# Kernel optimization log

Hardware: AMD Instinct MI355X
Metric: run time of the kernel (lower is better)

## Reference

```python
"""Hybrid bidirectional encoder layer (parallel head groups, Hymba-style) applied to two request batches with shared weights.

Inputs:  x_prompt (BATCH, SEQ, D_MODEL), x_sample (DEC_BATCH, DEC_SEQ, D_MODEL), stacked per-layer weights (leading DEPTH axis).
Outputs: (y_prompt (BATCH, SEQ, D_MODEL), y_sample (DEC_BATCH, DEC_SEQ, D_MODEL)).

Per layer:
  h = RMSNorm(x); one combined input projection h @ w_in, columns partitioned between
    MLA group (q low-rank latent, kv low-rank latent, decoupled rotary key) and
    GLA group (q, k, v, low-rank decay gates fwd/bwd, output gate).
  MLA: bidirectional softmax attention over all positions (128-query blocks), rotary on decoupled dims.
  GLA: chunked gated linear attention, one scan per direction with separate decay gates, summed.
  concat(MLA heads, GLA heads) @ w_out -> RMSNorm -> residual add.
  squared-ReLU MLP with sandwich RMSNorms -> residual add.
"""
import jax, jax.numpy as jnp
from jax import lax
import numpy as np

D_MODEL = 2048
BATCH = 4
SEQ = 4096
DEPTH = 1
DEC_BATCH = 1
DEC_SEQ = 16384

MLA_HEADS = 8
QK_NOPE = 128
QK_ROPE = 64
V_HEAD = 128
Q_LORA = 512
KV_LORA = 512
ROPE_THETA = 10000.0
Q_BLOCK = 128
GLA_HEADS = 4
GLA_DK = 128
GLA_DV = 256
GLA_GATE_RANK = 16
GLA_GATE_NORM = 16.0
GLA_CHUNK = 64
D_FF = 4 * D_MODEL
MIX_WIDTH = MLA_HEADS * V_HEAD + GLA_HEADS * GLA_DV
EPS = 1e-6

IN_SPLITS = (Q_LORA, KV_LORA, QK_ROPE, GLA_HEADS * GLA_DK, GLA_HEADS * GLA_DK, GLA_HEADS * GLA_DV, GLA_GATE_RANK, GLA_GATE_RANK, GLA_HEADS * GLA_DV)
IN_WIDTH = sum(IN_SPLITS)


def rms_norm(x, w):
    xf = x.astype(jnp.float32)
    y = xf * lax.rsqrt(jnp.mean(xf * xf, axis=-1, keepdims=True) + EPS)
    return (y * w.astype(jnp.float32)).astype(x.dtype)


def rope_tables(L):
    inv = 1.0 / (ROPE_THETA ** (jnp.arange(0, QK_ROPE, 2, dtype=jnp.float32) / QK_ROPE))
    ang = jnp.arange(L, dtype=jnp.float32)[:, None] * inv[None, :]
    return jnp.cos(ang), jnp.sin(ang)


def apply_rope(x, cos, sin):
    xf = x.astype(jnp.float32)
    x1, x2 = xf[..., :QK_ROPE // 2], xf[..., QK_ROPE // 2:]
    return jnp.concatenate([x1 * cos - x2 * sin, x2 * cos + x1 * sin], axis=-1).astype(x.dtype)


def mla_attention(c_q, c_kv, k_rope, q_a_norm, w_q_b, kv_a_norm, w_kv_b):
    B, L, _ = c_q.shape
    cos, sin = rope_tables(L)
    q = (rms_norm(c_q, q_a_norm) @ w_q_b).reshape(B, L, MLA_HEADS, QK_NOPE + QK_ROPE)
    q_nope = q[..., :QK_NOPE]
    q_rope = apply_rope(q[..., QK_NOPE:], cos[:, None, :], sin[:, None, :])
    kv = (rms_norm(c_kv, kv_a_norm) @ w_kv_b).reshape(B, L, MLA_HEADS, QK_NOPE + V_HEAD)
    k_nope, v = kv[..., :QK_NOPE], kv[..., QK_NOPE:]
    k_pe = apply_rope(k_rope, cos, sin)
    scale = (QK_NOPE + QK_ROPE) ** -0.5
    nb = L // Q_BLOCK
    qn_blocks = q_nope.reshape(B, nb, Q_BLOCK, MLA_HEADS, QK_NOPE).transpose(1, 0, 2, 3, 4)
    qr_blocks = q_rope.reshape(B, nb, Q_BLOCK, MLA_HEADS, QK_ROPE).transpose(1, 0, 2, 3, 4)

    def attend(blk):
        qn, qr = blk
        s = jnp.einsum('bqhd,bkhd->bhqk', qn, k_nope) + jnp.einsum('bqhr,bkr->bhqk', qr, k_pe)
        p = jax.nn.softmax(s.astype(jnp.float32) * scale, axis=-1).astype(v.dtype)
        return jnp.einsum('bhqk,bkhd->bqhd', p, v)

    o = lax.map(attend, (qn_blocks, qr_blocks))
    return o.transpose(1, 0, 2, 3, 4).reshape(B, L, MLA_HEADS * V_HEAD)


def gla_scan(q, k, v, log_g):
    B, L, H, DK = q.shape
    DV = v.shape[-1]
    N = L // GLA_CHUNK

    def to_chunks(t):
        return t.reshape(B, N, GLA_CHUNK, H, t.shape[-1]).transpose(1, 0, 3, 2, 4)

    qc, kc, vc, gc = to_chunks(q), to_chunks(k), to_chunks(v), to_chunks(log_g)
    causal_in_chunk = jnp.tril(jnp.ones((GLA_CHUNK, GLA_CHUNK), dtype=bool))

    def step(S, xs):
        qi, ki, vi, gi = xs
        b = jnp.cumsum(gi, axis=2)
        b_last = b[:, :, -1:, :]
        q_dec = qi * jnp.exp(b)
        k_inv = ki * jnp.exp(-b)
        k_tail = ki * jnp.exp(b_last - b)
        a = jnp.where(causal_in_chunk, jnp.einsum('bhid,bhjd->bhij', q_dec, k_inv), 0.0)
        o = jnp.einsum('bhij,bhjv->bhiv', a, vi) + jnp.einsum('bhid,bhdv->bhiv', q_dec, S)
        S = S * jnp.exp(b_last)[:, :, 0, :, None] + jnp.einsum('bhjd,bhjv->bhdv', k_tail, vi)
        return S, o

    S0 = jnp.zeros((B, H, DK, DV), jnp.float32)
    _, o = lax.scan(step, S0, (qc, kc, vc, gc))
    return o.transpose(1, 0, 3, 2, 4).reshape(B, L, H, DV)


def gla_mixer(gq, gk, gv, gf, gb, og, w_gk_f, b_gk_f, w_gk_b, b_gk_b, gla_norm):
    B, L, _ = gq.shape
    f32 = jnp.float32
    qh = gq.astype(f32).reshape(B, L, GLA_HEADS, GLA_DK) * (GLA_DK ** -0.5)
    kh = gk.astype(f32).reshape(B, L, GLA_HEADS, GLA_DK)
    vh = gv.astype(f32).reshape(B, L, GLA_HEADS, GLA_DV)
    lg_f = (jax.nn.log_sigmoid((gf @ w_gk_f + b_gk_f).astype(f32)) / GLA_GATE_NORM).reshape(B, L, GLA_HEADS, GLA_DK)
    lg_b = (jax.nn.log_sigmoid((gb @ w_gk_b + b_gk_b).astype(f32)) / GLA_GATE_NORM).reshape(B, L, GLA_HEADS, GLA_DK)
    flip = lambda t: jnp.flip(t, axis=1)
    o = gla_scan(qh, kh, vh, lg_f) + flip(gla_scan(flip(qh), flip(kh), flip(vh), flip(lg_b)))
    o = rms_norm(o, gla_norm)
    o = o * jax.nn.silu(og.astype(f32)).reshape(B, L, GLA_HEADS, GLA_DV)
    return o.reshape(B, L, GLA_HEADS * GLA_DV).astype(gq.dtype)


def encoder_layer(x, w_in, q_a_norm, w_q_b, kv_a_norm, w_kv_b, w_gk_f, b_gk_f, w_gk_b, b_gk_b, gla_norm, w_out, pre_mix_norm, post_mix_norm, pre_mlp_norm, post_mlp_norm, w_up, w_down):
    split_points = np.cumsum(IN_SPLITS)[:-1].tolist()
    h = rms_norm(x, pre_mix_norm)
    c_q, c_kv, k_rope, gq, gk, gv, gf, gb, og = jnp.split(h @ w_in, split_points, axis=-1)
    mla_out = mla_attention(c_q, c_kv, k_rope, q_a_norm, w_q_b, kv_a_norm, w_kv_b)
    gla_out = gla_mixer(gq, gk, gv, gf, gb, og, w_gk_f, b_gk_f, w_gk_b, b_gk_b, gla_norm)
    mix = jnp.concatenate([mla_out, gla_out], axis=-1) @ w_out
    x = x + rms_norm(mix, post_mix_norm)
    h = rms_norm(x, pre_mlp_norm)
    f = jnp.square(jax.nn.relu(h @ w_up)) @ w_down
    return x + rms_norm(f, post_mlp_norm)


def trunk(x, w_in, q_a_norm, w_q_b, kv_a_norm, w_kv_b, w_gk_f, b_gk_f, w_gk_b, b_gk_b, gla_norm, w_out, pre_mix_norm, post_mix_norm, pre_mlp_norm, post_mlp_norm, w_up, w_down):
    for l in range(DEPTH):
        x = encoder_layer(x, w_in[l], q_a_norm[l], w_q_b[l], kv_a_norm[l], w_kv_b[l], w_gk_f[l], b_gk_f[l], w_gk_b[l], b_gk_b[l], gla_norm[l], w_out[l], pre_mix_norm[l], post_mix_norm[l], pre_mlp_norm[l], post_mlp_norm[l], w_up[l], w_down[l])
    return x


def setup_inputs(seed: int = 0) -> dict:
    key = jax.random.key(seed)
    ks = jax.random.split(key, 19)
    f32 = jnp.float32
    nrm = lambda k, shape, fan_in: jax.random.normal(k, shape, f32) * (fan_in ** -0.5)
    gain = lambda k, n: 1.0 + 0.02 * jax.random.normal(k, (DEPTH, n), f32)
    return {
        'x_prompt': jax.random.normal(ks[0], (BATCH, SEQ, D_MODEL), f32),
        'x_sample': jax.random.normal(ks[1], (DEC_BATCH, DEC_SEQ, D_MODEL), f32),
        'w_in': nrm(ks[2], (DEPTH, D_MODEL, IN_WIDTH), D_MODEL),
        'q_a_norm': gain(ks[3], Q_LORA),
        'w_q_b': nrm(ks[4], (DEPTH, Q_LORA, MLA_HEADS * (QK_NOPE + QK_ROPE)), Q_LORA),
        'kv_a_norm': gain(ks[5], KV_LORA),
        'w_kv_b': nrm(ks[6], (DEPTH, KV_LORA, MLA_HEADS * (QK_NOPE + V_HEAD)), KV_LORA),
        'w_gk_f': nrm(ks[7], (DEPTH, GLA_GATE_RANK, GLA_HEADS * GLA_DK), GLA_GATE_RANK),
        'b_gk_f': 0.1 * jax.random.normal(ks[8], (DEPTH, GLA_HEADS * GLA_DK), f32),
        'w_gk_b': nrm(ks[9], (DEPTH, GLA_GATE_RANK, GLA_HEADS * GLA_DK), GLA_GATE_RANK),
        'b_gk_b': 0.1 * jax.random.normal(ks[10], (DEPTH, GLA_HEADS * GLA_DK), f32),
        'gla_norm': gain(ks[11], GLA_DV),
        'w_out': nrm(ks[12], (DEPTH, MIX_WIDTH, D_MODEL), MIX_WIDTH),
        'pre_mix_norm': gain(ks[13], D_MODEL),
        'post_mix_norm': gain(ks[14], D_MODEL),
        'pre_mlp_norm': gain(ks[15], D_MODEL),
        'post_mlp_norm': gain(ks[16], D_MODEL),
        'w_up': nrm(ks[17], (DEPTH, D_MODEL, D_FF), D_MODEL),
        'w_down': nrm(ks[18], (DEPTH, D_FF, D_MODEL), D_FF),
    }


def reference(x_prompt, x_sample, w_in, q_a_norm, w_q_b, kv_a_norm, w_kv_b, w_gk_f, b_gk_f, w_gk_b, b_gk_b, gla_norm, w_out, pre_mix_norm, post_mix_norm, pre_mlp_norm, post_mlp_norm, w_up, w_down):
    y_prompt = trunk(x_prompt, w_in, q_a_norm, w_q_b, kv_a_norm, w_kv_b, w_gk_f, b_gk_f, w_gk_b, b_gk_b, gla_norm, w_out, pre_mix_norm, post_mix_norm, pre_mlp_norm, post_mlp_norm, w_up, w_down)
    y_sample = trunk(x_sample, w_in, q_a_norm, w_q_b, kv_a_norm, w_kv_b, w_gk_f, b_gk_f, w_gk_b, b_gk_b, gla_norm, w_out, pre_mix_norm, post_mix_norm, pre_mlp_norm, post_mlp_norm, w_up, w_down)
    return (y_prompt, y_sample)
```

## Files before the change

### kernel.hip

```cpp
#include <hip/hip_runtime.h>
#include <hip/hip_cooperative_groups.h>
#include <cstdio>
namespace cg = cooperative_groups;

#define DI __device__ __forceinline__
#define LAS __attribute__((address_space(3)))
typedef unsigned short bf16_t;
typedef short bf16x8 __attribute__((ext_vector_type(8)));
typedef short s16x4 __attribute__((ext_vector_type(4)));
typedef float f32x2 __attribute__((ext_vector_type(2)));
typedef float f32x4 __attribute__((ext_vector_type(4)));
typedef float f32x16 __attribute__((ext_vector_type(16)));
typedef unsigned u32x2 __attribute__((ext_vector_type(2)));
typedef unsigned u32x4 __attribute__((ext_vector_type(4)));
typedef __bf16 bfv2 __attribute__((ext_vector_type(2)));

constexpr int T = 32768, TP = 16384, DM = 2048, DFF = 8192;
constexpr float EPS = 1e-6f;
constexpr int NIN_PAD = 4352;
constexpr float QSCALE = 0.07216878364870323f * 1.4426950408889634f;
constexpr float GLA_QS = 0.08838834764831845f;

constexpr size_t MiB = 1u << 20;
constexpr size_t OFF_WIN = 0, OFF_WQB = 17 * MiB, OFF_WKVB = OFF_WQB + 3 * MiB / 2, OFF_WOUT = OFF_WKVB + 2 * MiB,
                 OFF_WUP = OFF_WOUT + 8 * MiB, OFF_WDOWN = OFF_WUP + 32 * MiB;
constexpr size_t OFF_RS0 = 93 * MiB, OFF_RS2 = OFF_RS0 + 128 * 1024, OFF_CTR = OFF_RS2 + 128 * 1024,
                 OFF_SSQA = 94 * MiB, OFF_SSQM = 96 * MiB, OFF_ROPE = 100 * MiB;
constexpr size_t OFF_PROJG = 104 * MiB;
constexpr size_t OFF_PROJS = 296 * MiB;
constexpr size_t OFF_PROJA = 312 * MiB;
constexpr size_t OFF_XB = 376 * MiB;
constexpr size_t OFF_KPE = 504 * MiB;
constexpr size_t OFF_MIX = 104 * MiB;
constexpr size_t OFF_U = 104 * MiB;
constexpr size_t WS_NEED = 512 * MiB;
constexpr size_t DO_Q = 0, DO_OF = 96 * MiB, DO_OB = 160 * MiB, DO_P1 = 224 * MiB, DO_LSE = 240 * MiB;

constexpr int LDS_BYTES = 157696 + 512;
constexpr int N_IDLE_LATE = 4 * 656;
constexpr int N_SSPLIT = 4, N_ATTQ = 64 + N_SSPLIT + 64;

struct Params {
  const float *x0, *x1, *w_in, *q_a_norm, *w_q_b, *kv_a_norm, *w_kv_b, *w_gk_f, *b_gk_f, *w_gk_b, *b_gk_b, *gla_norm, *w_out,
      *pre_mix, *post_mix, *pre_mlp, *post_mlp, *w_up, *w_down;
  char* out; char* ws;
};

__device__ const double ROPE_INV[32] = {
1.0, 0.7498942093324559, 0.5623413251903491, 0.4216965034285823,
0.31622776601683794, 0.23713737056616555, 0.1778279410038923, 0.1333521432163324,
0.1, 0.07498942093324558, 0.056234132519034905, 0.042169650342858224,
0.03162277660168379, 0.02371373705661655, 0.01778279410038923, 0.01333521432163324,
0.01, 0.007498942093324559, 0.005623413251903491, 0.004216965034285823,
0.00316227766016838, 0.0023713737056616554, 0.001778279410038923, 0.001333521432163324,
0.001, 0.0007498942093324559, 0.0005623413251903491, 0.0004216965034285823,
0.00031622776601683794, 0.00023713737056616554, 0.0001778279410038923, 0.0001333521432163324};

DI unsigned pk2(float a, float b) { f32x2 v = {a, b}; bfv2 r = __builtin_convertvector(v, bfv2); return __builtin_bit_cast(unsigned, r); }
DI float bflo(unsigned w) { return __uint_as_float(w << 16); }
DI float bfhi(unsigned w) { return __uint_as_float(w & 0xffff0000u); }
DI float bf2f(short h) { return __uint_as_float(((unsigned)(unsigned short)h) << 16); }
DI float wave_sum(float v) {
#pragma unroll
  for (int o = 32; o > 0; o >>= 1) v += __shfl_xor(v, o);
  return v;
}
DI int crow(int r, int hi) { return (r & 3) + 8 * (r >> 2) + 4 * hi; }
DI bf16x8 pack8(const f32x16& x, int s) {
  u32x4 w = {pk2(x[8 * s + 0], x[8 * s + 1]), pk2(x[8 * s + 2], x[8 * s + 3]), pk2(x[8 * s + 4], x[8 * s + 5]), pk2(x[8 * s + 6], x[8 * s + 7])};
  return __builtin_bit_cast(bf16x8, w);
}
#define MFMA32(a, b, c) __builtin_amdgcn_mfma_f32_32x32x16_bf16((a), (b), (c), 0, 0, 0)

DI int colmap_in(int n) {
  if (n < 1024) return n;
  if (n < 3072) return n + 64;
  if (n < 4096) return n + 96;
  if (n < 4160) { const int m = n - 4096; return 1024 + (m >> 1) + 32 * (m & 1); }
  if (n < 4192) return 3136 + (n - 4160);
  return -1;
}
DI int colmap_qb(int n) {
  if (n < 1024) return (n >> 7) * 192 + (n & 127);
  const int m = n - 1024, h = m >> 6, r = m & 63;
  return h * 192 + 128 + (r >> 1) + 32 * (r & 1);
}
template <int CM>
DI void convT_tile(const float* __restrict__ src, int ldsrc, const float* __restrict__ gain, bf16_t* __restrict__ dst, int K, int k0, int n0, float* tile) {
  const int tid = threadIdx.x;
  {
    const int nn = tid & 63, kk0 = tid >> 6;
    const int n = n0 + nn;
    const int sc = CM == 1 ? colmap_in(n) : (CM == 2 ? colmap_qb(n) : n);
#pragma unroll
    for (int r = 0; r < 8; ++r) {
      const int kk = kk0 + 8 * r;
      float v = 0.f;
      if (sc >= 0) { v = src[(size_t)(k0 + kk) * ldsrc + sc]; if (gain) v *= gain[k0 + kk]; }
      tile[kk * 65 + nn] = v;
    }
  }
  __syncthreads();
  {
    const int kk8 = (tid & 7) * 8, n2 = tid >> 3;
    float v[8];
#pragma unroll
    for (int j = 0; j < 8; ++j) v[j] = tile[(kk8 + j) * 65 + n2];
    u32x4 w = {pk2(v[0], v[1]), pk2(v[2], v[3]), pk2(v[4], v[5]), pk2(v[6], v[7])};
    *(u32x4*)(dst + (size_t)(n0 + n2) * K + k0 + kk8) = w;
  }
  __syncthreads();
}

template <int CM>
DI void convT_tile4(const float* __restrict__ src, int ldsrc, const float* __restrict__ gain, bf16_t* __restrict__ dst, int K, int k0, int n0, float* tile) {
  const int tid = threadIdx.x;
  const int nn = tid & 63, kk0 = tid >> 6;
  const int sc = CM == 1 ? colmap_in(n0 + nn) : (CM == 2 ? colmap_qb(n0 + nn) : n0 + nn);
  float v[4][8];
#pragma unroll
  for (int t = 0; t < 4; ++t)
#pragma unroll
    for (int r = 0; r < 8; ++r) v[t][r] = sc >= 0 ? __builtin_nontemporal_load(src + (size_t)(k0 + 64 * t + kk0 + 8 * r) * ldsrc + sc) : 0.f;
  if (gain) {
#pragma unroll
    for (int t = 0; t < 4; ++t)
#pragma unroll
      for (int r = 0; r < 8; ++r) v[t][r] *= gain[k0 + 64 * t + kk0 + 8 * r];
  }
  const int kk8 = (tid & 7) * 8, n2 = tid >> 3;
#pragma unroll
  for (int t = 0; t < 4; ++t) {
#pragma unroll
    for (int r = 0; r < 8; ++r) tile[(kk0 + 8 * r) * 65 + nn] = v[t][r];
    __syncthreads();
    float w[8];
#pragma unroll
    for (int j = 0; j < 8; ++j) w[j] = tile[(kk8 + j) * 65 + n2];
    u32x4 o = {pk2(w[0], w[1]), pk2(w[2], w[3]), pk2(w[4], w[5]), pk2(w[6], w[7])};
    *(u32x4*)(dst + (size_t)(n0 + n2) * K + k0 + 64 * t + kk8) = o;
    __syncthreads();
  }
}

DI void phase0(const Params& p, char* lds) {
  const int tid = threadIdx.x, lane = tid & 63;
  char* ws = p.ws;
  if (blockIdx.x == 0) { for (int i = tid; i < 544; i += 512) ((unsigned*)(ws + OFF_CTR))[i] = i == 512 ? (unsigned)N_IDLE_LATE : 0u; for (int i = tid; i < 3200; i += 512) ((unsigned*)(ws + OFF_CTR))[1024 + i] = 0u; }
  {
    f32x2* tab = (f32x2*)(ws + OFF_ROPE);
    for (int idx = blockIdx.x * 512 + tid; idx < 16384 * 32; idx += gridDim.x * 512) {
      const int pos = idx >> 5, i = idx & 31;
      const double ang = (double)pos * ROPE_INV[i];
      const double kq = __builtin_rint(ang * 0.6366197723675814);
      double r = ang - kq * 1.5707963267948966;
      r = r - kq * 6.123233995736766e-17;
      const double r2 = r * r;
      double sn = r * (1.0 + r2 * (-1.0 / 6 + r2 * (1.0 / 120 + r2 * (-1.0 / 5040 + r2 * (1.0 / 362880 + r2 * (-1.0 / 39916800 + r2 * (1.0 / 6227020800.0)))))));
      double cs = 1.0 + r2 * (-0.5 + r2 * (1.0 / 24 + r2 * (-1.0 / 720 + r2 * (1.0 / 40320 + r2 * (-1.0 / 3628800 + r2 * (1.0 / 479001600.0 + r2 * (-1.0 / 87178291200.0)))))));
      const int q = ((int)kq) & 3;
      double c, s;
// ... 130 lines not shown
      PG8_LDB(B1, 0, 1); PG8_STAGE(PG8_SB(0, 0), b2, voffB);
      PG8_BAR; PG8_WAIT_L(0); PG8_MMA(0, 1, At, B1); PG8_BAR;
      PG8_LDA(At, 0, 1); PG8_STAGE(PG8_SA(0, 0), a2, voffA);
      PG8_BAR; PG8_WAIT_L(0); PG8_MMA(1, 0, At, B0); PG8_BAR; PG8_SCHED;
      PG8_STAGE(PG8_SB(0, 1), b2 + hstepB, voffB);
      PG8_WAIT_V(6); PG8_BAR; PG8_MMA(1, 1, At, B1); PG8_BAR;
      PG8_LDB(B0, 1, 0); PG8_SCHED; PG8_LDA(At, 1, 0); PG8_STAGE(PG8_SA(0, 1), a2 + hstepA, voffA);
      PG8_WAIT_L(8); PG8_BAR; PG8_WAIT_L(0); PG8_MMA(0, 0, At, B0); PG8_BAR; PG8_SCHED;
      PG8_LDB(B1, 1, 1); PG8_STAGE(PG8_SB(1, 0), b3, voffB);
      PG8_BAR; PG8_WAIT_L(0); PG8_MMA(0, 1, At, B1); PG8_BAR;
      PG8_LDA(At, 1, 1); PG8_STAGE(PG8_SA(1, 0), a3, voffA);
      PG8_BAR; PG8_WAIT_L(0); PG8_MMA(1, 0, At, B0); PG8_BAR; PG8_SCHED;
      PG8_STAGE(PG8_SB(1, 1), b3 + hstepB, voffB);
      PG8_WAIT_V(6); PG8_BAR; PG8_MMA(1, 1, At, B1); PG8_BAR;
    }
    E(acc, cur, wr, wc, fr, fq);
    if (!has_next) break;
#pragma unroll
    for (int a = 0; a < 2; ++a)
#pragma unroll
      for (int b = 0; b < 2; ++b)
#pragma unroll
        for (int m = 0; m < 4; ++m)
#pragma unroll
          for (int n = 0; n < 2; ++n) acc[a][b][m][n] = (f32x4){0.f, 0.f, 0.f, 0.f};
    cur = nxt; cA = nA; cB = nB; ++ui;
  }
  PG8_WAIT_V(0);
  if (wr == 0) PG8_BAR;
  PG8_BAR;
#undef PG8_AK
#undef PG8_SA
#undef PG8_SB
#undef PG8_STAGE
#undef PG8_LDA
#undef PG8_LDB
#undef PG8_MMA
#undef PG8_WAIT_V
#undef PG8_WAIT_L
#undef PG8_BAR
#undef PG8_SCHED
}
}

enum { EP_IN = 0, EP_Q = 1, EP_KV = 2, EP_MIX = 3, EP_UP = 4, EP_DOWN = 5 };
template <int MODE> struct Epi {
  char* ws; char* dout; int rowbase;
  DI void operator()(const f32x4 (&acc)[2][2][4][2], const pg8::Unit& u, int wr, int wc, int fr, int fq) const {
    const int pn = u.pn;
    const int cl = wc * 32 + 8 * fq;
#pragma unroll
    for (int ai = 0; ai < 2; ++ai)
#pragma unroll
      for (int m = 0; m < 4; ++m) {
        const int row = u.pm * 256 + ai * 128 + wr * 64 + m * 16 + fr;
        const int grow = rowbase + row;
        float rs = 1.f;
        if (MODE == EP_IN) rs = ((const float*)(ws + OFF_RS0))[grow];
        if (MODE == EP_UP) rs = ((const float*)(ws + OFF_RS2))[grow];
        if (MODE == EP_Q || MODE == EP_KV) {
          const f32x4* sp = (const f32x4*)(ws + OFF_SSQA) + (size_t)grow * 4 + (MODE == EP_KV ? 2 : 0);
          const f32x4 s0 = sp[0], s1 = sp[1];
          const float ss = (s0[0] + s0[1]) + (s0[2] + s0[3]) + (s1[0] + s1[1]) + (s1[2] + s1[3]);
          rs = __builtin_amdgcn_rsqf(ss * (1.0f / 512) + EPS);
          if (MODE == EP_Q) rs *= QSCALE;
        }
        float ssq = 0.f;
#pragma unroll
        for (int bj = 0; bj < 2; ++bj) {
          f32x4 v0 = acc[ai][bj][m][0] * rs, v1 = acc[ai][bj][m][1] * rs;
          if (MODE == EP_IN || MODE == EP_MIX || MODE == EP_DOWN) {
#pragma unroll
            for (int j = 0; j < 4; ++j) ssq += v0[j] * v0[j] + v1[j] * v1[j];
          }
          if (MODE == EP_UP) {
#pragma unroll
            for (int j = 0; j < 4; ++j) { float a = fmaxf(v0[j], 0.f), b = fmaxf(v1[j], 0.f); v0[j] = a * a; v1[j] = b * b; }
          }
          bf16_t* dst;
          const int ct = bj * 128 + cl;
          if (MODE == EP_IN) {
            if (pn < 4) dst = (bf16_t*)(ws + OFF_PROJA) + (size_t)grow * 1024 + pn * 256 + ct;
            else if (pn < 16) dst = (bf16_t*)(ws + OFF_PROJG) + (size_t)grow * 3072 + (pn - 4) * 256 + ct;
            else if (ct < 64) {
              dst = (bf16_t*)(ws + OFF_KPE) + (size_t)grow * 64 + ct;
              const int pos = grow < TP ? (grow & 4095) : grow - TP;
              const f32x4* tb = (const f32x4*)((const f32x2*)(ws + OFF_ROPE) + pos * 32 + (ct >> 1));
              const f32x4 t0 = tb[0], t1 = tb[1];
              f32x4 o0, o1;
              o0[0] = v0[0] * t0[0] - v0[1] * t0[1]; o0[1] = v0[1] * t0[0] + v0[0] * t0[1];
              o0[2] = v0[2] * t0[2] - v0[3] * t0[3]; o0[3] = v0[3] * t0[2] + v0[2] * t0[3];
              o1[0] = v1[0] * t1[0] - v1[1] * t1[1]; o1[1] = v1[1] * t1[0] + v1[0] * t1[1];
              o1[2] = v1[2] * t1[2] - v1[3] * t1[3]; o1[3] = v1[3] * t1[2] + v1[2] * t1[3];
              v0 = o0; v1 = o1;
            }
            else dst = (bf16_t*)(ws + OFF_PROJS) + (size_t)grow * 256 + ct;
          } else if (MODE == EP_Q) {
            if (pn < 4) dst = (bf16_t*)(dout + DO_Q) + (size_t)grow * 1536 + (pn * 2 + bj) * 192 + cl;
            else {
              const int mm = (pn - 4) * 256 + ct, h = mm >> 6, r = mm & 63;
              dst = (bf16_t*)(dout + DO_Q) + (size_t)grow * 1536 + h * 192 + 128 + r;
              const int pos = grow < TP ? (grow & 4095) : grow - TP;
              const f32x4* tb = (const f32x4*)((const f32x2*)(ws + OFF_ROPE) + pos * 32 + (r >> 1));
              const f32x4 t0 = tb[0], t1 = tb[1];
              f32x4 o0, o1;
              o0[0] = v0[0] * t0[0] - v0[1] * t0[1]; o0[1] = v0[1] * t0[0] + v0[0] * t0[1];
              o0[2] = v0[2] * t0[2] - v0[3] * t0[3]; o0[3] = v0[3] * t0[2] + v0[2] * t0[3];
              o1[0] = v1[0] * t1[0] - v1[1] * t1[1]; o1[1] = v1[1] * t1[0] + v1[0] * t1[1];
              o1[2] = v1[2] * t1[2] - v1[3] * t1[3]; o1[3] = v1[3] * t1[2] + v1[2] * t1[3];
              v0 = o0; v1 = o1;
            }
          } else if (MODE == EP_KV) {
            dst = (bf16_t*)(ws + OFF_XB) + (size_t)grow * 2048 + pn * 256 + ct;
          } else if (MODE == EP_MIX) {
            dst = (bf16_t*)(ws + OFF_MIX) + (size_t)grow * 2048 + pn * 256 + ct;
          } else if (MODE == EP_UP) {
            dst = (bf16_t*)(ws + OFF_U) + (size_t)row * 8192 + pn * 256 + ct;
          } else {
            dst = (bf16_t*)dout + (size_t)grow * 4096 + pn * 256 + ct;
          }
          u32x4 w = {pk2(v0[0], v0[1]), pk2(v0[2], v0[3]), pk2(v1[0], v1[1]), pk2(v1[2], v1[3])};
          *(u32x4*)dst = w;
        }
        if (MODE == EP_IN || MODE == EP_MIX || MODE == EP_DOWN) {
          ssq += __shfl_xor(ssq, 16); ssq += __shfl_xor(ssq, 32);
          if (fq == 0) {
            if (MODE == EP_IN) { if (pn < 4) ((float*)(ws + OFF_SSQA))[(size_t)grow * 16 + pn * 4 + wc] = ssq; }
            else ((float*)(ws + OFF_SSQM))[(size_t)grow * 32 + pn * 4 + wc] = ssq;
          }
        }
      }
  }
};

template <int MODE>
DI void run_gemm(const Params& p, char* lds, const bf16_t* A, int lda, const bf16_t* Bt, int M, int N, int K, int rowbase, long segd = 0, int tsplit = 1 << 30) {
  pg8::Gemm g; g.A = A; g.Bt = Bt; g.M = M; g.N = N; g.K = K; g.lda = lda; g.segd = segd; g.tsplit = tsplit;
  pg8::StaticOrder S; S.init(M, N, gridDim.x, blockIdx.x, MODE == EP_UP ? 4 : pg8::WGM);
  Epi<MODE> E; E.ws = p.ws; E.dout = p.out; E.rowbase = rowbase;
  pg8::gemm_phase((LAS unsigned char*)lds, g, S, E);
}

constexpr int A_SHM_V = 64 * 128 * 2, A_SHM_K = 64 * 128 * 2, A_SHM_P = 64 * 64 * 2;
#define KSWZ(row, colB) ((row) * 256 + ((colB) ^ (((row) & 15) << 4)))
#define PSWZ(row, colB) ((row) * 128 + ((colB) ^ ((((row) >> 1) & 7) << 4)))
#define SBAR() __builtin_amdgcn_sched_barrier(0)
constexpr float ATH = 11.5f;
DI void a_partialSM(f32x16& p0, f32x16& p1, float& m_reg, float& mn, float& alpha) {
  float pmax = p0[0];
#pragma unroll
  for (int r = 1; r < 16; ++r) pmax = fmaxf(pmax, p0[r]);
#pragma unroll
  for (int r = 0; r < 16; ++r) pmax = fmaxf(pmax, p1[r]);
  { auto rr = __builtin_amdgcn_permlane32_swap(__float_as_uint(pmax), __float_as_uint(pmax), false, false);
    pmax = fmaxf(__uint_as_float(rr[0]), __uint_as_float(rr[1])); }
  if (__builtin_expect(__all(pmax - m_reg <= ATH), 1)) { mn = m_reg; alpha = 1.f; }
  else { mn = fmaxf(m_reg, pmax); alpha = __builtin_amdgcn_exp2f(m_reg - mn); m_reg = mn; }
#pragma unroll
  for (int r = 0; r < 16; ++r) p0[r] = p0[r] - mn;
#pragma unroll
  for (int r = 0; r < 16; ++r) p1[r] = p1[r] - mn;
#pragma unroll
  for (int r = 0; r < 16; ++r) p0[r] = __builtin_amdgcn_exp2f(p0[r]);
}
DI void a_finishSM(f32x16& p0, f32x16& p1, float alpha, float& l_reg, bf16x8& pa0, bf16x8& pa1, bf16x8& pa2, bf16x8& pa3) {
#pragma unroll
  for (int r = 0; r < 16; ++r) p1[r] = __builtin_amdgcn_exp2f(p1[r]);
  float ps = 0;
#pragma unroll
  for (int r = 0; r < 16; ++r) ps += p0[r];
#pragma unroll
  for (int r = 0; r < 16; ++r) ps += p1[r];
  { auto rr = __builtin_amdgcn_permlane32_swap(__float_as_uint(ps), __float_as_uint(ps), false, false);
    ps = __uint_as_float(rr[0]) + __uint_as_float(rr[1]); }
  l_reg = l_reg * alpha + ps;
#define PK4(P, BASE, OUT) do { unsigned a0 = pk2(P[BASE + 0], P[BASE + 1]), a1 = pk2(P[BASE + 2], P[BASE + 3]);   \
    unsigned b0 = pk2(P[BASE + 4], P[BASE + 5]), b1 = pk2(P[BASE + 6], P[BASE + 7]);                              \
    auto r0 = __builtin_amdgcn_permlane32_swap(a0, b0, false, false); auto r1 = __builtin_amdgcn_permlane32_swap(a1, b1, false, false); \
// ... 295 lines not shown
        const s16x4 l0 = tr_read<v_rd_off(0, 0, 0)>(vbase), h0 = tr_read<v_rd_off(0, 0, 1)>(vbase), l1 = tr_read<v_rd_off(0, 1, 0)>(vbase), h1 = tr_read<v_rd_off(0, 1, 1)>(vbase);
        const s16x4 l2 = tr_read<v_rd_off(0, 2, 0)>(vbase), h2 = tr_read<v_rd_off(0, 2, 1)>(vbase), l3 = tr_read<v_rd_off(0, 3, 0)>(vbase), h3 = tr_read<v_rd_off(0, 3, 1)>(vbase);
        asm volatile("s_waitcnt lgkmcnt(0)" ::: "memory"); SBAR();
        vb[0] = (bf16x8){l0[0], l0[1], l0[2], l0[3], h0[0], h0[1], h0[2], h0[3]};
        vb[1] = (bf16x8){l1[0], l1[1], l1[2], l1[3], h1[0], h1[1], h1[2], h1[3]};
        vb[2] = (bf16x8){l2[0], l2[1], l2[2], l2[3], h2[0], h2[1], h2[2], h2[3]};
        vb[3] = (bf16x8){l3[0], l3[1], l3[2], l3[3], h3[0], h3[1], h3[2], h3[3]};
      }
      const char* xa0 = lds + G_XS + r32 * KTS + hi * 16;
      const char* xa1 = lds + G_XS + (32 + r32) * KTS + hi * 16;
#pragma unroll
      for (int ks = 0; ks < 2; ++ks) O0 = MFMA32(*(const bf16x8*)(xa0 + ks * 32), vb[ks], O0);
#pragma unroll
      for (int ks = 0; ks < 4; ++ks) O1 = MFMA32(*(const bf16x8*)(xa1 + ks * 32), vb[ks], O1);
#pragma unroll
      for (int dkb = 0; dkb < 4; ++dkb) {
#pragma unroll
        for (int s = 0; s < 2; ++s) {
          const bf16x8 xs = pack8(S[dkb], s);
          const char* qa = lds + G_QD + r32 * QDS + (32 * dkb + 16 * s) * 2 + hi * 8;
          {
            const s16x4 lo = *(const s16x4*)(qa), hh = *(const s16x4*)(qa + 16);
            const bf16x8 pa = {lo[0], lo[1], lo[2], lo[3], hh[0], hh[1], hh[2], hh[3]};
            O0 = MFMA32(pa, xs, O0);
          }
          {
            const s16x4 lo = *(const s16x4*)(qa + 32 * QDS), hh = *(const s16x4*)(qa + 32 * QDS + 16);
            const bf16x8 pa = {lo[0], lo[1], lo[2], lo[3], hh[0], hh[1], hh[2], hh[3]};
            O1 = MFMA32(pa, xs, O1);
          }
        }
      }
      const float* dec = (const float*)(lds + G_DEC);
#pragma unroll
      for (int dkb = 0; dkb < 4; ++dkb) {
#pragma unroll
        for (int q4 = 0; q4 < 4; ++q4) {
          const f32x4 d0 = *(const f32x4*)(dec + 32 * dkb + 8 * q4 + 4 * hi);
#pragma unroll
          for (int j = 0; j < 4; ++j) S[dkb][4 * q4 + j] *= d0[j];
        }
        const char* ka = lds + G_KT + (32 * dkb + r32) * KTS + hi * 16;
#pragma unroll
        for (int ks = 0; ks < 4; ++ks) S[dkb] = MFMA32(*(const bf16x8*)(ka + ks * 32), vb[ks], S[dkb]);
      }
    }
    {
      char* ot = lds + G_OT + wid * 4096 + r32 * 2;
#pragma unroll
      for (int r = 0; r < 16; ++r) {
        const int i0 = crow(r, hi);
        *(short*)(ot + i0 * 64) = (short)(pk2(O0[r], O0[r]) & 0xffffu);
        *(short*)(ot + (32 + i0) * 64) = (short)(pk2(O1[r], O1[r]) & 0xffffu);
      }
    }
    }
  }
  if (act) { const int lane_v = lane; GFL_READ(); GFL_STORE(NC - 1); }
#undef GLOAD
#undef GFL_READ
#undef GFL_STORE
}

DI void phase_kpe(const Params& p) {
  const bf16_t* PS = (const bf16_t*)(p.ws + OFF_PROJS);
  unsigned* KPE = (unsigned*)(p.ws + OFF_KPE);
  const f32x2* tab = (const f32x2*)(p.ws + OFF_ROPE);
  for (int idx = blockIdx.x * 512 + threadIdx.x; idx < T * 32; idx += gridDim.x * 512) {
    const int tok = idx >> 5, i = idx & 31;
    const int pos = tok < TP ? (tok & 4095) : tok - TP;
    const float k1 = bf2f((short)PS[(size_t)tok * 256 + i]), k2 = bf2f((short)PS[(size_t)tok * 256 + 32 + i]);
    const f32x2 cs = tab[pos * 32 + i];
    KPE[idx] = pk2(k1 * cs[0] - k2 * cs[1], k2 * cs[0] + k1 * cs[1]);
  }
}
DI void phase_e0(const Params& p) {
  const int tid = threadIdx.x, lane = tid & 63;
  const bf16_t* PG = (const bf16_t*)(p.ws + OFF_PROJG);
  bf16_t* OF = (bf16_t*)(p.out + DO_OF); const bf16_t* OBk = (const bf16_t*)(p.out + DO_OB);
  const int gw = blockIdx.x * 8 + (tid >> 6), nw = gridDim.x * 8;
  float gn[16];
#pragma unroll
  for (int j = 0; j < 16; ++j) gn[j] = p.gla_norm[(lane & 15) * 16 + j];
  for (int row = gw; row < T; row += nw) {
    const u32x4* a = (const u32x4*)(OF + (size_t)row * 1024 + lane * 16);
    const u32x4* b = (const u32x4*)(OBk + (size_t)row * 1024 + lane * 16);
    const u32x4* gp = (const u32x4*)(PG + (size_t)row * 3072 + 2048 + lane * 16);
    float v[16], gg[16];
#pragma unroll
    for (int q = 0; q < 2; ++q) { const u32x4 x = __builtin_nontemporal_load(a + q), y = __builtin_nontemporal_load(b + q), z = __builtin_nontemporal_load(gp + q);
#pragma unroll
      for (int j = 0; j < 4; ++j) { v[q * 8 + 2 * j] = bflo(x[j]) + bflo(y[j]); v[q * 8 + 2 * j + 1] = bfhi(x[j]) + bfhi(y[j]);
        gg[q * 8 + 2 * j] = bflo(z[j]); gg[q * 8 + 2 * j + 1] = bfhi(z[j]); } }
    float ss = 0.f;
#pragma unroll
    for (int j = 0; j < 16; ++j) ss += v[j] * v[j];
    ss += __shfl_xor(ss, 1); ss += __shfl_xor(ss, 2); ss += __shfl_xor(ss, 4); ss += __shfl_xor(ss, 8);
    const float rs = __builtin_amdgcn_rsqf(ss * (1.0f / 256) + EPS);
    float o[16];
#pragma unroll
    for (int j = 0; j < 16; ++j) { const float s = gg[j] / (1.f + __expf(-gg[j])); o[j] = v[j] * rs * gn[j] * s; }
    u32x4 w0 = {pk2(o[0], o[1]), pk2(o[2], o[3]), pk2(o[4], o[5]), pk2(o[6], o[7])};
    u32x4 w1 = {pk2(o[8], o[9]), pk2(o[10], o[11]), pk2(o[12], o[13]), pk2(o[14], o[15])};
    u32x4* d = (u32x4*)(OF + (size_t)row * 1024 + lane * 16);
    d[0] = w0; d[1] = w1;
  }
}
DI void phase_combine(const Params& p) {
  const int tid = threadIdx.x, lane = tid & 63;
  bf16_t* MO = (bf16_t*)(p.ws + OFF_PROJA);
  const bf16_t* P1 = (const bf16_t*)(p.out + DO_P1);
  const float* L0 = (const float*)(p.out + DO_LSE); const float* L1 = L0 + 8 * N_SSPLIT * 256;
  const int gw = blockIdx.x * 8 + (tid >> 6), nw = gridDim.x * 8;
  for (int j = gw; j < 8 * N_SSPLIT * 256; j += nw) {
    const int si = j >> 8, h = si / N_SSPLIT, blk = 64 - N_SSPLIT + (si % N_SSPLIT);
    const long row = (long)TP + blk * 256 + (j & 255);
    const float l0 = L0[j], l1 = L1[j], m = fmaxf(l0, l1);
    const float w0 = __builtin_amdgcn_exp2f(l0 - m), w1 = __builtin_amdgcn_exp2f(l1 - m), inv = __builtin_amdgcn_rcpf(w0 + w1);
    unsigned* d = (unsigned*)(MO + row * 1024 + h * 128) + lane;
    const unsigned a = *d, b = ((const unsigned*)(P1 + (long)j * 1024))[lane];
    *d = pk2((w0 * bflo(a) + w1 * bflo(b)) * inv, (w0 * bfhi(a) + w1 * bfhi(b)) * inv);
  }
}
DI void phase_e1(const Params& p) {
  const int tid = threadIdx.x, lane = tid & 63;
  const bf16_t* MIX = (const bf16_t*)(p.ws + OFF_MIX);
  bf16_t* XB1 = (bf16_t*)(p.ws + OFF_XB);
  float* X1 = (float*)p.out; float* rs2 = (float*)(p.ws + OFF_RS2);
  const float* ssqm = (const float*)(p.ws + OFF_SSQM);
  const int gw = blockIdx.x * 8 + (tid >> 6), nw = gridDim.x * 8;
  f32x4 gv[8];
#pragma unroll
  for (int i = 0; i < 8; ++i) gv[i] = *(const f32x4*)(p.post_mix + (i * 64 + lane) * 4);
  for (int row0 = gw; row0 < T; row0 += 2 * nw) {
    const int row1 = row0 + nw;
    const float* src0 = row0 < TP ? p.x0 + (size_t)row0 * DM : p.x1 + (size_t)(row0 - TP) * DM;
    const float* src1 = row1 < TP ? p.x0 + (size_t)row1 * DM : p.x1 + (size_t)(row1 - TP) * DM;
    float sp0 = lane < 32 ? ssqm[(size_t)row0 * 32 + lane] : 0.f, sp1 = lane < 32 ? ssqm[(size_t)row1 * 32 + lane] : 0.f;
    f32x4 xa[8], xb[8]; u32x2 ma[8], mb[8];
#pragma unroll
    for (int i = 0; i < 8; ++i) { const int c = (i * 64 + lane) * 4;
      xa[i] = __builtin_nontemporal_load((const f32x4*)(src0 + c)); ma[i] = __builtin_nontemporal_load((const u32x2*)(MIX + (size_t)row0 * DM + c));
      xb[i] = __builtin_nontemporal_load((const f32x4*)(src1 + c)); mb[i] = __builtin_nontemporal_load((const u32x2*)(MIX + (size_t)row1 * DM + c)); }
    sp0 = wave_sum(sp0); sp1 = wave_sum(sp1);
    const float ra = __builtin_amdgcn_rsqf(sp0 * (1.0f / DM) + EPS), rb = __builtin_amdgcn_rsqf(sp1 * (1.0f / DM) + EPS);
    float sa = 0.f, sb = 0.f;
#pragma unroll
    for (int i = 0; i < 8; ++i) { const int c = (i * 64 + lane) * 4;
      f32x4 y, z;
      y[0] = xa[i][0] + bflo(ma[i][0]) * ra * gv[i][0]; y[1] = xa[i][1] + bfhi(ma[i][0]) * ra * gv[i][1];
      y[2] = xa[i][2] + bflo(ma[i][1]) * ra * gv[i][2]; y[3] = xa[i][3] + bfhi(ma[i][1]) * ra * gv[i][3];
      z[0] = xb[i][0] + bflo(mb[i][0]) * rb * gv[i][0]; z[1] = xb[i][1] + bfhi(mb[i][0]) * rb * gv[i][1];
      z[2] = xb[i][2] + bflo(mb[i][1]) * rb * gv[i][2]; z[3] = xb[i][3] + bfhi(mb[i][1]) * rb * gv[i][3];
      sa += y[0] * y[0] + y[1] * y[1] + y[2] * y[2] + y[3] * y[3];
      sb += z[0] * z[0] + z[1] * z[1] + z[2] * z[2] + z[3] * z[3];
      u32x2 w0 = {pk2(y[0], y[1]), pk2(y[2], y[3])}, w1 = {pk2(z[0], z[1]), pk2(z[2], z[3])};
      *(u32x2*)(XB1 + (size_t)row0 * DM + c) = w0; *(u32x2*)(XB1 + (size_t)row1 * DM + c) = w1; }
    sa = wave_sum(sa); sb = wave_sum(sb);
    if (lane == 0) { rs2[row0] = __builtin_amdgcn_rsqf(sa * (1.0f / DM) + EPS); rs2[row1] = __builtin_amdgcn_rsqf(sb * (1.0f / DM) + EPS); }
  }
}
DI void phase_e2(const Params& p) {
  const int tid = threadIdx.x, lane = tid & 63;
  const bf16_t* XB1 = (const bf16_t*)(p.ws + OFF_XB);
  float* OUT = (float*)p.out;
  const float* ssqm = (const float*)(p.ws + OFF_SSQM);
  const int gw = blockIdx.x * 8 + (tid >> 6), nw = gridDim.x * 8;
  f32x4 gv[8];
#pragma unroll
  for (int i = 0; i < 8; ++i) gv[i] = *(const f32x4*)(p.post_mlp + (i * 64 + lane) * 4);
  for (int row0 = gw; row0 < T; row0 += 2 * nw) {
    const int row1 = row0 + nw;
    float sp0 = lane < 32 ? ssqm[(size_t)row0 * 32 + lane] : 0.f, sp1 = lane < 32 ? ssqm[(size_t)row1 * 32 + lane] : 0.f;
    u32x2 xa[8], xb[8], fa[8], fb[8];
#pragma unroll
    for (int i = 0; i < 8; ++i) { const int c = (i * 64 + lane) * 4;
      xa[i] = __builtin_nontemporal_load((const u32x2*)(XB1 + (size_t)row0 * DM + c)); fa[i] = __builtin_nontemporal_load((const u32x2*)((const bf16_t*)(OUT + (size_t)row0 * DM) + c));
      xb[i] = __builtin_nontemporal_load((const u32x2*)(XB1 + (size_t)row1 * DM + c)); fb[i] = __builtin_nontemporal_load((const u32x2*)((const bf16_t*)(OUT + (size_t)row1 * DM) + c)); }
    sp0 = wave_sum(sp0); sp1 = wave_sum(sp1);
    const float ra = __builtin_amdgcn_rsqf(sp0 * (1.0f / DM) + EPS), rb = __builtin_amdgcn_rsqf(sp1 * (1.0f / DM) + EPS);
    f32x4 ya[8], yb[8];
#pragma unroll
    for (int i = 0; i < 8; ++i) {
      ya[i][0] = bflo(xa[i][0]) + bflo(fa[i][0]) * ra * gv[i][0]; ya[i][1] = bfhi(xa[i][0]) + bfhi(fa[i][0]) * ra * gv[i][1];
      ya[i][2] = bflo(xa[i][1]) + bflo(fa[i][1]) * ra * gv[i][2]; ya[i][3] = bfhi(xa[i][1]) + bfhi(fa[i][1]) * ra * gv[i][3];
      yb[i][0] = bflo(xb[i][0]) + bflo(fb[i][0]) * rb * gv[i][0]; yb[i][1] = bfhi(xb[i][0]) + bfhi(fb[i][0]) * rb * gv[i][1];
      yb[i][2] = bflo(xb[i][1]) + bflo(fb[i][1]) * rb * gv[i][2]; yb[i][3] = bfhi(xb[i][1]) + bfhi(fb[i][1]) * rb * gv[i][3]; }
    asm volatile("s_waitcnt vmcnt(0)" ::: "memory");
// ... 19 lines not shown
      __syncthreads();
      const int v = *sh;
      if (v >= 6) break;
#ifndef NO_GLA
      gla_task(p, v < 2 ? 2 * y + v : 16 + 4 * y + (v - 2), lds);
#endif
    }
  }
  for (int d = 0; d < 8; ++d) {
    const int y = (xcd + d) & 7;
    for (;;) {
      __syncthreads();
      if (threadIdx.x == 0) *sh = (int)atomicAdd(ctr + 256 + 32 * y, 1u);
      __syncthreads();
      const int v = *sh;
      if (v >= N_ATTQ) break;
      int seqstart, len, blk, kbeg = 0; float* lse = nullptr; const int h = y;
      bf16_t* ob = nullptr;
      if (v < 64 - N_SSPLIT) { seqstart = TP; len = 16384; blk = v; }
      else if (v < 64 + N_SSPLIT) {
        const int w = v - (64 - N_SSPLIT), i = w >> 1, half = w & 1, si = y * N_SSPLIT + i;
        seqstart = TP; len = 8192; kbeg = half * 8192; blk = 64 - N_SSPLIT + i;
        lse = (float*)(p.out + DO_LSE) + half * (8 * N_SSPLIT * 256) + si * 256;
        if (half) ob = (bf16_t*)(p.out + DO_P1) + (long)si * 256 * 1024;
      } else { const int v2 = v - (64 + N_SSPLIT); seqstart = (v2 >> 4) * 4096; len = 4096; blk = v2 & 15; }
      const long q0 = (long)seqstart + blk * 256, k0 = (long)seqstart + kbeg;
      if (ob == nullptr) ob = MO + q0 * 1024 + h * 128;
#ifndef NO_ATT
      attn_unit(Q + q0 * 1536 + h * 192, KV + k0 * 2048 + h * 256, KV + k0 * 2048 + h * 256 + 128, KPE + k0 * 64, ob, len, lse, lds);
#endif
    }
  }
  for (;;) {
    __syncthreads();
    if (threadIdx.x == 0) *sh = (int)atomicAdd(ctr + 512, 4u);
    __syncthreads();
    const int t0 = *sh;
    if (t0 >= N_LATE) break;
    conv_late_tile4(p, t0, lds);
  }
}

DI void gbar(unsigned* bar, unsigned k, char* lds) {
  asm volatile("s_waitcnt vmcnt(0)" ::: "memory");
  __syncthreads();
  if (threadIdx.x == 0) {
    volatile unsigned* st = (volatile unsigned*)(lds + 157696 + 64);
    const unsigned x = (unsigned)__builtin_amdgcn_s_getreg((3 << 11) | 20) & 0xFu;
    unsigned nloc, nx;
    if (k == 1u) {
      unsigned spins = 0;
      for (;;) {
        unsigned sum = 0, cnt = 0, mine = 0;
        for (unsigned j = 0; j < 16; ++j) { const unsigned c = __hip_atomic_load(bar + 2048 + 64 * j, __ATOMIC_RELAXED, __HIP_MEMORY_SCOPE_AGENT); sum += c; cnt += c ? 1u : 0u; mine = j == x ? c : mine; }
        nloc = mine ? mine : 1u; nx = cnt ? cnt : 1u;
        if (sum == gridDim.x || ++spins > (1u << 20)) break;
        __builtin_amdgcn_s_sleep(1);
      }
      st[0] = nloc; st[1] = nx;
    } else { nloc = st[0]; nx = st[1]; }
    const unsigned old = __hip_atomic_fetch_add(bar + 128 + 64 * x, 1u, __ATOMIC_RELAXED, __HIP_MEMORY_SCOPE_AGENT);
    if (old + 1u == k * nloc) {
      __builtin_amdgcn_fence(__ATOMIC_RELEASE, "agent");
      asm volatile("s_waitcnt vmcnt(0)" ::: "memory");
      const unsigned og = __hip_atomic_fetch_add(bar, 1u, __ATOMIC_RELAXED, __HIP_MEMORY_SCOPE_AGENT);
      if (og + 1u == k * nx) __hip_atomic_store(bar + 64, k, __ATOMIC_RELAXED, __HIP_MEMORY_SCOPE_AGENT);
    }
    { unsigned spins = 0; while (__hip_atomic_load(bar + 64, __ATOMIC_RELAXED, __HIP_MEMORY_SCOPE_AGENT) < k) { __builtin_amdgcn_s_sleep(1); if (++spins > (1u << 22)) break; } }
    __builtin_amdgcn_fence(__ATOMIC_ACQUIRE, "agent");
    asm volatile("s_waitcnt vmcnt(0)" ::: "memory");
  }
  __syncthreads();
}

__global__ void __launch_bounds__(512) mega(Params p, int ph_lo, int ph_hi) {
  extern __shared__ __attribute__((aligned(16))) char lds[];
  cg::grid_group grid = cg::this_grid();
#ifndef PH_MASK
#define PH_MASK 0xfff
#endif
#define PHASE(k, ...) if (((PH_MASK >> k) & 1) && ph_lo <= k && k < ph_hi) { if (k == 1) { grid.sync(); if (threadIdx.x == 0) __hip_atomic_fetch_add((unsigned*)(p.ws + OFF_CTR) + 1024 + 2048 + 64 * ((unsigned)__builtin_amdgcn_s_getreg((3 << 11) | 20) & 0xFu), 1u, __ATOMIC_RELAXED, __HIP_MEMORY_SCOPE_AGENT); } else if (k > 1) gbar((unsigned*)(p.ws + OFF_CTR) + 1024, (unsigned)(k - 1), lds); __VA_ARGS__; }
  PHASE(0, phase0(p, lds))
  PHASE(1, run_gemm<EP_IN>(p, lds, (const bf16_t*)(p.ws + OFF_XB), 2048, (const bf16_t*)(p.ws + OFF_WIN), T, NIN_PAD, 2048, 0); conv_idle_round(p, lds))
  PHASE(2, run_gemm<EP_Q>(p, lds, (const bf16_t*)(p.ws + OFF_PROJA), 1024, (const bf16_t*)(p.ws + OFF_WQB), T, 1536, 512, 0);
           run_gemm<EP_KV>(p, lds, (const bf16_t*)(p.ws + OFF_PROJA) + 512, 1024, (const bf16_t*)(p.ws + OFF_WKVB), T, 2048, 512, 0))
  PHASE(3, phase_mixer(p, lds))
  PHASE(4, phase_combine(p); phase_e0(p))
  PHASE(5, run_gemm<EP_MIX>(p, lds, (const bf16_t*)(p.ws + OFF_PROJA), 1024, (const bf16_t*)(p.ws + OFF_WOUT), T, 2048, 2048, 0,
                            (long)((p.out + DO_OF) - (p.ws + OFF_PROJA)) - 2048, 16))
  PHASE(6, phase_e1(p))
  PHASE(7, run_gemm<EP_UP>(p, lds, (const bf16_t*)(p.ws + OFF_XB), 2048, (const bf16_t*)(p.ws + OFF_WUP), TP, DFF, 2048, 0))
  PHASE(8, run_gemm<EP_DOWN>(p, lds, (const bf16_t*)(p.ws + OFF_U), 8192, (const bf16_t*)(p.ws + OFF_WDOWN), TP, 2048, 8192, 0))
  PHASE(9, run_gemm<EP_UP>(p, lds, (const bf16_t*)(p.ws + OFF_XB) + (size_t)TP * 2048, 2048, (const bf16_t*)(p.ws + OFF_WUP), TP, DFF, 2048, TP))
  PHASE(10, run_gemm<EP_DOWN>(p, lds, (const bf16_t*)(p.ws + OFF_U), 8192, (const bf16_t*)(p.ws + OFF_WDOWN), TP, 2048, 8192, TP))
  PHASE(11, phase_e2(p))
}

extern "C" void kernel_launch(void* const* d_in, const int* in_sizes, int n_in, void* d_out, int out_size,
                              void* d_ws, size_t ws_size, hipStream_t stream) {
  static int grid_blocks = 0;
  if (!grid_blocks) {
    if (hipFuncSetAttribute((const void*)mega, hipFuncAttributeMaxDynamicSharedMemorySize, LDS_BYTES) != hipSuccess) fprintf(stderr, "set attr failed\n");
    int dev = 0, cus = 0, per_cu = 0;
    (void)hipGetDevice(&dev);
    (void)hipDeviceGetAttribute(&cus, hipDeviceAttributeMultiprocessorCount, dev);
    (void)hipOccupancyMaxActiveBlocksPerMultiprocessor(&per_cu, mega, 512, LDS_BYTES);
    if (per_cu < 1) { fprintf(stderr, "occupancy query returned %d\n", per_cu); per_cu = 1; }
    grid_blocks = cus;
  }
  if (n_in != 19 || ws_size < WS_NEED || out_size != T * DM) { fprintf(stderr, "kernel_launch: unexpected sizes n_in %d ws %zu out %d\n", n_in, ws_size, out_size); return; }
  Params p{};
  const float** pp = (const float**)&p;
  for (int i = 0; i < 19; ++i) pp[i] = (const float*)d_in[i];
  p.out = (char*)d_out; p.ws = (char*)d_ws;
  int lo = 0, hi = 12;
  void* args[] = {&p, &lo, &hi};
  hipError_t e = hipLaunchCooperativeKernel((void*)mega, dim3(grid_blocks), dim3(512), args, LDS_BYTES, stream);
  if (e != hipSuccess) fprintf(stderr, "cooperative launch failed: %s (grid %d)\n", hipGetErrorString(e), grid_blocks);
}
```

Before: 5.204 ms.

## Move rotary key computation to separate pass and batch GLA output-norm loads

The decoupled rotary key is no longer rotated in the input-projection GEMM epilogue. The column map now stores it contiguously in the side projection buffer, and a separate phase_kpe pass applies rotary at the start of phase 2. The GLA output-gate/norm pass now issues loads for four rows before computing, to expose more memory-level parallelism. This simplifies the GEMM epilogue at the cost of an extra read/write pass over the rotary key, and the batched loads raise register pressure.

```diff
diff --git a/kernel.hip b/kernel.hip
--- a/kernel.hip
+++ b/kernel.hip
@@ -76,7 +76,7 @@
   if (n < 1024) return n;
   if (n < 3072) return n + 64;
   if (n < 4096) return n + 96;
-  if (n < 4160) { const int m = n - 4096; return 1024 + (m >> 1) + 32 * (m & 1); }
+  if (n < 4160) return 1024 + (n - 4096);
   if (n < 4192) return 3136 + (n - 4160);
   return -1;
 }
@@ -373,18 +373,6 @@
           if (MODE == EP_IN) {
             if (pn < 4) dst = (bf16_t*)(ws + OFF_PROJA) + (size_t)grow * 1024 + pn * 256 + ct;
             else if (pn < 16) dst = (bf16_t*)(ws + OFF_PROJG) + (size_t)grow * 3072 + (pn - 4) * 256 + ct;
-            else if (ct < 64) {
-              dst = (bf16_t*)(ws + OFF_KPE) + (size_t)grow * 64 + ct;
-              const int pos = grow < TP ? (grow & 4095) : grow - TP;
-              const f32x4* tb = (const f32x4*)((const f32x2*)(ws + OFF_ROPE) + pos * 32 + (ct >> 1));
-              const f32x4 t0 = tb[0], t1 = tb[1];
-              f32x4 o0, o1;
-              o0[0] = v0[0] * t0[0] - v0[1] * t0[1]; o0[1] = v0[1] * t0[0] + v0[0] * t0[1];
-              o0[2] = v0[2] * t0[2] - v0[3] * t0[3]; o0[3] = v0[3] * t0[2] + v0[2] * t0[3];
-              o1[0] = v1[0] * t1[0] - v1[1] * t1[1]; o1[1] = v1[1] * t1[0] + v1[0] * t1[1];
-              o1[2] = v1[2] * t1[2] - v1[3] * t1[3]; o1[3] = v1[3] * t1[2] + v1[2] * t1[3];
-              v0 = o0; v1 = o1;
-            }
             else dst = (bf16_t*)(ws + OFF_PROJS) + (size_t)grow * 256 + ct;
           } else if (MODE == EP_Q) {
             if (pn < 4) dst = (bf16_t*)(dout + DO_Q) + (size_t)grow * 1536 + (pn * 2 + bj) * 192 + cl;
@@ -846,28 +834,35 @@
   float gn[16];
 #pragma unroll
   for (int j = 0; j < 16; ++j) gn[j] = p.gla_norm[(lane & 15) * 16 + j];
-  for (int row = gw; row < T; row += nw) {
-    const u32x4* a = (const u32x4*)(OF + (size_t)row * 1024 + lane * 16);
-    const u32x4* b = (const u32x4*)(OBk + (size_t)row * 1024 + lane * 16);
-    const u32x4* gp = (const u32x4*)(PG + (size_t)row * 3072 + 2048 + lane * 16);
-    float v[16], gg[16];
-#pragma unroll
-    for (int q = 0; q < 2; ++q) { const u32x4 x = __builtin_nontemporal_load(a + q), y = __builtin_nontemporal_load(b + q), z = __builtin_nontemporal_load(gp + q);
-#pragma unroll
-      for (int j = 0; j < 4; ++j) { v[q * 8 + 2 * j] = bflo(x[j]) + bflo(y[j]); v[q * 8 + 2 * j + 1] = bfhi(x[j]) + bfhi(y[j]);
-        gg[q * 8 + 2 * j] = bflo(z[j]); gg[q * 8 + 2 * j + 1] = bfhi(z[j]); } }
-    float ss = 0.f;
-#pragma unroll
-    for (int j = 0; j < 16; ++j) ss += v[j] * v[j];
-    ss += __shfl_xor(ss, 1); ss += __shfl_xor(ss, 2); ss += __shfl_xor(ss, 4); ss += __shfl_xor(ss, 8);
-    const float rs = __builtin_amdgcn_rsqf(ss * (1.0f / 256) + EPS);
-    float o[16];
-#pragma unroll
-    for (int j = 0; j < 16; ++j) { const float s = gg[j] / (1.f + __expf(-gg[j])); o[j] = v[j] * rs * gn[j] * s; }
-    u32x4 w0 = {pk2(o[0], o[1]), pk2(o[2], o[3]), pk2(o[4], o[5]), pk2(o[6], o[7])};
-    u32x4 w1 = {pk2(o[8], o[9]), pk2(o[10], o[11]), pk2(o[12], o[13]), pk2(o[14], o[15])};
-    u32x4* d = (u32x4*)(OF + (size_t)row * 1024 + lane * 16);
-    d[0] = w0; d[1] = w1;
+  for (int row0 = gw; row0 < T; row0 += 4 * nw) {
+    u32x4 xa[4][2], ya[4][2], za[4][2];
+#pragma unroll
+    for (int k = 0; k < 4; ++k) { const size_t row = (size_t)row0 + (size_t)k * nw;
+      const u32x4* a = (const u32x4*)(OF + row * 1024 + lane * 16);
+      const u32x4* b = (const u32x4*)(OBk + row * 1024 + lane * 16);
+      const u32x4* gp = (const u32x4*)(PG + row * 3072 + 2048 + lane * 16);
+#pragma unroll
+      for (int q = 0; q < 2; ++q) { xa[k][q] = __builtin_nontemporal_load(a + q); ya[k][q] = __builtin_nontemporal_load(b + q); za[k][q] = __builtin_nontemporal_load(gp + q); } }
+#pragma unroll
+    for (int k = 0; k < 4; ++k) { const size_t row = (size_t)row0 + (size_t)k * nw;
+      float v[16], gg[16];
+#pragma unroll
+      for (int q = 0; q < 2; ++q)
+#pragma unroll
+        for (int j = 0; j < 4; ++j) { v[q * 8 + 2 * j] = bflo(xa[k][q][j]) + bflo(ya[k][q][j]); v[q * 8 + 2 * j + 1] = bfhi(xa[k][q][j]) + bfhi(ya[k][q][j]);
+          gg[q * 8 + 2 * j] = bflo(za[k][q][j]); gg[q * 8 + 2 * j + 1] = bfhi(za[k][q][j]); }
+      float ss = 0.f;
+#pragma unroll
+      for (int j = 0; j < 16; ++j) ss += v[j] * v[j];
+      ss += __shfl_xor(ss, 1); ss += __shfl_xor(ss, 2); ss += __shfl_xor(ss, 4); ss += __shfl_xor(ss, 8);
+      const float rs = __builtin_amdgcn_rsqf(ss * (1.0f / 256) + EPS);
+      float o[16];
+#pragma unroll
+      for (int j = 0; j < 16; ++j) { const float sg = gg[j] / (1.f + __expf(-gg[j])); o[j] = v[j] * rs * gn[j] * sg; }
+      u32x4 w0 = {pk2(o[0], o[1]), pk2(o[2], o[3]), pk2(o[4], o[5]), pk2(o[6], o[7])};
+      u32x4 w1 = {pk2(o[8], o[9]), pk2(o[10], o[11]), pk2(o[12], o[13]), pk2(o[14], o[15])};
+      u32x4* d = (u32x4*)(OF + row * 1024 + lane * 16);
+      d[0] = w0; d[1] = w1; }
   }
 }
 DI void phase_combine(const Params& p) {
@@ -1053,7 +1048,7 @@
 #define PHASE(k, ...) if (((PH_MASK >> k) & 1) && ph_lo <= k && k < ph_hi) { if (k == 1) { grid.sync(); if (threadIdx.x == 0) __hip_atomic_fetch_add((unsigned*)(p.ws + OFF_CTR) + 1024 + 2048 + 64 * ((unsigned)__builtin_amdgcn_s_getreg((3 << 11) | 20) & 0xFu), 1u, __ATOMIC_RELAXED, __HIP_MEMORY_SCOPE_AGENT); } else if (k > 1) gbar((unsigned*)(p.ws + OFF_CTR) + 1024, (unsigned)(k - 1), lds); __VA_ARGS__; }
   PHASE(0, phase0(p, lds))
   PHASE(1, run_gemm<EP_IN>(p, lds, (const bf16_t*)(p.ws + OFF_XB), 2048, (const bf16_t*)(p.ws + OFF_WIN), T, NIN_PAD, 2048, 0); conv_idle_round(p, lds))
-  PHASE(2, run_gemm<EP_Q>(p, lds, (const bf16_t*)(p.ws + OFF_PROJA), 1024, (const bf16_t*)(p.ws + OFF_WQB), T, 1536, 512, 0);
+  PHASE(2, phase_kpe(p); run_gemm<EP_Q>(p, lds, (const bf16_t*)(p.ws + OFF_PROJA), 1024, (const bf16_t*)(p.ws + OFF_WQB), T, 1536, 512, 0);
            run_gemm<EP_KV>(p, lds, (const bf16_t*)(p.ws + OFF_PROJA) + 512, 1024, (const bf16_t*)(p.ws + OFF_WKVB), T, 2048, 512, 0))
   PHASE(3, phase_mixer(p, lds))
   PHASE(4, phase_combine(p); phase_e0(p))
```

After: 5.151 ms. Within noise of the previous version (-1.0%).
